# Performance work log

Measured on AMD Instinct MI355X. Metric: run time of the kernel, lower is better.

## Reference

```python
"""Hybrid bidirectional encoder trunk: DEPTH layers, each with parallel head groups (Hymba style).

Per layer (sandwich RMSNorm around every sub-layer, post-norm output added to the residual):
  x += 0.5 * post( SwiGLU_1( pre(x) ) )                      # macaron half-step FFN
  x +=       post( W_out [ A | B | C ]( pre(x) @ W_in ) )      # parallel token mixers
  x += 0.5 * post( SwiGLU_2( pre(x) ) )                      # macaron half-step FFN
  A: windowed GQA (+-128 tokens), learned per-head sink logit, shared T5 relative bias, banded blocks
  B: bidirectional HGRN2 (state expansion, lower-bounded forget gates, chunkwise), gated RMSNorm output
  C: global GQA with per-head QK-RMSNorm and 2-D axial rotary over the (t // GRID_W, t % GRID_W) grid,
     swept in 128-query blocks
Inputs: x (BATCH, SEQ, D_MODEL) float32 plus per-layer stacked weights.  Output: (BATCH, SEQ, D_MODEL).
"""
import math
import jax, jax.numpy as jnp
from jax import lax
import numpy as np

D_MODEL = 2048
BATCH = 1
SEQ = 8192
DEPTH = 4

HEAD_DIM = 64
A_HEADS = 12
A_KV_HEADS = 4
WINDOW = 128
A_BLOCK = 128
B_HEADS = 4
B_DK = 128
B_DV = 128
B_CHUNK = 16
C_HEADS = 12
C_KV_HEADS = 4
C_BLOCK = 128
ROPE_THETA = 10000.0
GRID_W = 64
REL_BUCKETS = 32
REL_MAX_DIST = 128
D_FF = 5632
EPS = 1e-6
NEG = -1e30

A_Q = A_HEADS * HEAD_DIM
A_KV = A_KV_HEADS * HEAD_DIM
B_W = B_HEADS * B_DK
B_VW = B_HEADS * B_DV
C_Q = C_HEADS * HEAD_DIM
C_KV = C_KV_HEADS * HEAD_DIM
IN_SPLITS = [A_Q, A_KV, A_KV, B_W, B_W, B_W, B_VW, B_VW, C_Q, C_KV, C_KV]
D_IN = sum(IN_SPLITS)
D_MIX = A_Q + B_VW + C_Q


def rms_norm(x, w):
    xf = x.astype(jnp.float32)
    y = xf * lax.rsqrt(jnp.mean(xf * xf, axis=-1, keepdims=True) + EPS)
    return (y * w.astype(jnp.float32)).astype(x.dtype)


def swiglu(x, wg, wu, wd):
    return (jax.nn.silu(x @ wg) * (x @ wu)) @ wd


def t5_bucket(rel):
    """Bidirectional T5 bucket of rel = key_pos - query_pos (int32)."""
    nb = REL_BUCKETS // 2
    max_exact = nb // 2
    n = jnp.abs(rel)
    nf = jnp.maximum(n, 1).astype(jnp.float32)
    large = max_exact + (jnp.log(nf / max_exact) / math.log(REL_MAX_DIST / max_exact)
                         * (nb - max_exact)).astype(jnp.int32)
    large = jnp.minimum(large, nb - 1)
    return jnp.where(rel > 0, nb, 0) + jnp.where(n < max_exact, n, large)


def axial_rope_tables(L):
    rows = L // GRID_W
    half = HEAD_DIM // 2
    inv = 1.0 / (ROPE_THETA ** (jnp.arange(0, half, 2, dtype=jnp.float32) / half))
    nf = inv.shape[0]
    row_ang = jnp.arange(rows, dtype=jnp.float32)[:, None] * inv
    col_ang = jnp.arange(GRID_W, dtype=jnp.float32)[:, None] * inv
    ang = jnp.concatenate([jnp.broadcast_to(row_ang[:, None, :], (rows, GRID_W, nf)),
                           jnp.broadcast_to(col_ang[None, :, :], (rows, GRID_W, nf))], axis=-1)
    ang = ang.reshape(L, 2 * nf)
    return jnp.cos(ang), jnp.sin(ang)


def apply_rope(x, cos, sin):
    xf = x.astype(jnp.float32).reshape(*x.shape[:-1], HEAD_DIM // 2, 2)
    x0, x1 = xf[..., 0], xf[..., 1]
    c = cos[None, :, None, :]
    s = sin[None, :, None, :]
    out = jnp.stack([x0 * c - x1 * s, x0 * s + x1 * c], axis=-1).reshape(x.shape)
    return out.astype(x.dtype)


def band_windows(t):
    B_, L = t.shape[0], t.shape[1]
    nb = L // A_BLOCK
    tp = jnp.pad(t, ((0, 0), (A_BLOCK, A_BLOCK), (0, 0), (0, 0)))
    tp = tp.reshape(B_, nb + 2, A_BLOCK, *t.shape[2:])
    return jnp.concatenate([tp[:, :-2], tp[:, 1:-1], tp[:, 2:]], axis=2)


def windowed_attention(q, k, v, sink, bias, valid):
    B_, L, _ = q.shape
    nb = L // A_BLOCK
    G = A_HEADS // A_KV_HEADS
    qb = q.reshape(B_, nb, A_BLOCK, A_KV_HEADS, G, HEAD_DIM)
    kw = band_windows(k.reshape(B_, L, A_KV_HEADS, HEAD_DIM))
    vw = band_windows(v.reshape(B_, L, A_KV_HEADS, HEAD_DIM))
    s = jnp.einsum('bnqkgd,bnskd->bnkgqs', qb, kw,
                   preferred_element_type=jnp.float32) * (HEAD_DIM ** -0.5)
    s = jnp.where(valid[None, :, None, None], s + bias, NEG)
    sink_col = jnp.broadcast_to(sink.astype(jnp.float32).reshape(A_KV_HEADS, G, 1, 1),
                                s.shape[:-1] + (1,))
    p = jax.nn.softmax(jnp.concatenate([s, sink_col], axis=-1), axis=-1)[..., :-1]
    o = jnp.einsum('bnkgqs,bnskd->bnqkgd', p.astype(v.dtype), vw)
    return o.reshape(B_, L, A_Q)


def chunked_linear_recurrence(q, k, v, log_f):
    """S_t = diag(f_t) S_{t-1} + k_t v_t^T ; o_t = S_t^T q_t, chunkwise.
    q,k,log_f: [B,L,H,DK]; v: [B,L,H,DV] -> o: [B,L,H,DV] float32."""
    B_, L, H, _ = q.shape
    n = L // B_CHUNK

    def chunks(a):
        return a.astype(jnp.float32).reshape(B_, n, B_CHUNK, H, a.shape[-1]).transpose(1, 0, 3, 2, 4)

    qc, kc, vc, gc = chunks(q), chunks(k), chunks(v), chunks(log_f)
    b = jnp.cumsum(gc, axis=-2)
    tri = jnp.tril(jnp.ones((B_CHUNK, B_CHUNK), dtype=bool))
    diff = jnp.where(tri[:, :, None], b[..., :, None, :] - b[..., None, :, :], -jnp.inf)
    att = jnp.einsum('nbhtc,nbhsc,nbhtsc->nbhts', qc, kc, jnp.exp(diff))
    intra = jnp.einsum('nbhts,nbhsv->nbhtv', att, vc)
    b_last = b[..., -1, :]
    chunk_kv = jnp.einsum('nbhsc,nbhsv->nbhcv', kc * jnp.exp(b_last[..., None, :] - b), vc)

    def step(S, inp):
        decay, kv = inp
        return decay[..., None] * S + kv, S

    S0 = jnp.zeros((B_, H, q.shape[-1], v.shape[-1]), jnp.float32)
    _, S_prev = lax.scan(step, S0, (jnp.exp(b_last), chunk_kv))
    inter = jnp.einsum('nbhtc,nbhcv->nbhtv', qc * jnp.exp(b), S_prev)
    return (intra + inter).transpose(1, 0, 3, 2, 4).reshape(B_, L, H, v.shape[-1])


def hgrn2_bidir(q_raw, zf, zb, i_raw, g_raw, lb, gnorm_w):
    B_, L, _ = q_raw.shape
    q = jax.nn.silu(q_raw).reshape(B_, L, B_HEADS, B_DK)
    v = i_raw.reshape(B_, L, B_HEADS, B_DV)

    def gates(z, lbd):
        z = z.astype(jnp.float32)
        lbd = lbd.astype(jnp.float32)
        log_f = jnp.logaddexp(jnp.log(lbd), jnp.log1p(-lbd) + jax.nn.log_sigmoid(z))
        kk = (1.0 - lbd) * jax.nn.sigmoid(-z)
        return (kk.reshape(B_, L, B_HEADS, B_DK), log_f.reshape(B_, L, B_HEADS, B_DK))

    kf, gf = gates(zf, lb[0])
    kb, gb = gates(zb, lb[1])
    o_fwd = chunked_linear_recurrence(q, kf, v, gf)
    flip = lambda a: jnp.flip(a, axis=1)
    o_bwd = flip(chunked_linear_recurrence(flip(q), flip(kb), flip(v), flip(gb)))
    o = rms_norm(o_fwd + o_bwd, gnorm_w) * jax.nn.silu(
        g_raw.astype(jnp.float32).reshape(B_, L, B_HEADS, B_DV))
    return o.reshape(B_, L, B_VW).astype(q_raw.dtype)


def axial_attention(q, k, v, qk_w, cos, sin):
    B_, L, _ = q.shape
    nb = L // C_BLOCK
    G = C_HEADS // C_KV_HEADS
    q = apply_rope(rms_norm(q.reshape(B_, L, C_HEADS, HEAD_DIM), qk_w[0]), cos, sin)
    k = apply_rope(rms_norm(k.reshape(B_, L, C_KV_HEADS, HEAD_DIM), qk_w[1]), cos, sin)
    v = v.reshape(B_, L, C_KV_HEADS, HEAD_DIM)
    qb = q.reshape(B_, nb, C_BLOCK, C_KV_HEADS, G, HEAD_DIM).transpose(1, 0, 2, 3, 4, 5)

    def block(qblk):
        s = jnp.einsum('bqkgd,bskd->bkgqs', qblk, k,
                       preferred_element_type=jnp.float32) * (HEAD_DIM ** -0.5)
        p = jax.nn.softmax(s, axis=-1)
        return jnp.einsum('bkgqs,bskd->bqkgd', p.astype(v.dtype), v)

    o = lax.map(block, qb)
    return o.transpose(1, 0, 2, 3, 4, 5).reshape(B_, L, C_Q)


def token_mix(h, w_in, w_out, sink, qk_w, lb, gnorm_w, bias, valid, cos, sin):
    proj = h @ w_in
    cuts = [int(c) for c in np.cumsum(IN_SPLITS)[:-1]]
    aq, ak, av, bq, bzf, bzb, bi, bg, cq, ck, cv = jnp.split(proj, cuts, axis=-1)
    ya = windowed_attention(aq, ak, av, sink, bias, valid)
    yb = hgrn2_bidir(bq, bzf, bzb, bi, bg, lb, gnorm_w)
    yc = axial_attention(cq, ck, cv, qk_w, cos, sin)
    return jnp.concatenate([ya, yb, yc], axis=-1) @ w_out


def setup_inputs(seed: int = 0) -> dict:
    key = jax.random.key(seed)
    ks = jax.random.split(key, 16)
    f32 = jnp.float32

    def nrm(k, shape, scale):
        return jax.random.normal(k, shape, f32) * scale

    return {
        "x": nrm(ks[0], (BATCH, SEQ, D_MODEL), 1.0),
        "w_in": nrm(ks[1], (DEPTH, D_MODEL, D_IN), D_MODEL ** -0.5),
        "w_out": nrm(ks[2], (DEPTH, D_MIX, D_MODEL), D_MIX ** -0.5),
        "ffn1_gate": nrm(ks[3], (DEPTH, D_MODEL, D_FF), D_MODEL ** -0.5),
        "ffn1_up": nrm(ks[4], (DEPTH, D_MODEL, D_FF), D_MODEL ** -0.5),
        "ffn1_down": nrm(ks[5], (DEPTH, D_FF, D_MODEL), D_FF ** -0.5),
        "ffn2_gate": nrm(ks[6], (DEPTH, D_MODEL, D_FF), D_MODEL ** -0.5),
        "ffn2_up": nrm(ks[7], (DEPTH, D_MODEL, D_FF), D_MODEL ** -0.5),
        "ffn2_down": nrm(ks[8], (DEPTH, D_FF, D_MODEL), D_FF ** -0.5),
        "norm_w": 1.0 + nrm(ks[9], (DEPTH, 6, D_MODEL), 0.02),
        "sink_logits": nrm(ks[10], (DEPTH, A_HEADS), 0.5),
        "qk_norm_w": 1.0 + nrm(ks[11], (DEPTH, 2, HEAD_DIM), 0.02),
        "hgrn_lb": nrm(ks[12], (DEPTH, 2, B_W), 0.1),
        "hgrn_norm_w": 1.0 + nrm(ks[13], (DEPTH, B_DV), 0.02),
        "rel_bias": nrm(ks[14], (REL_BUCKETS, A_HEADS), 0.1),
    }


def reference(x, w_in, w_out, ffn1_gate, ffn1_up, ffn1_down, ffn2_gate, ffn2_up, ffn2_down,
              norm_w, sink_logits, qk_norm_w, hgrn_lb, hgrn_norm_w, rel_bias):
    B_, L, _ = x.shape
    nb = L // A_BLOCK
    G = A_HEADS // A_KV_HEADS
    qi = jnp.arange(A_BLOCK)[:, None]
    sj = jnp.arange(3 * A_BLOCK)[None, :]
    rel = sj - A_BLOCK - qi
    band = jnp.abs(rel) <= WINDOW
    key_abs = (jnp.arange(nb)[:, None] - 1) * A_BLOCK + jnp.arange(3 * A_BLOCK)[None, :]
    in_range = (key_abs >= 0) & (key_abs < L)
    valid = band[None] & in_range[:, None, :]
    bias = rel_bias.astype(jnp.float32)[t5_bucket(rel)]
    bias = bias.transpose(2, 0, 1).reshape(A_KV_HEADS, G, A_BLOCK, 3 * A_BLOCK)
    cos, sin = axial_rope_tables(L)
    lb_c = jnp.cumsum(jax.nn.softmax(hgrn_lb.astype(jnp.float32), axis=0), axis=0)
    lbs = lb_c - lb_c[0:1]
    for l in range(DEPTH):
        h = rms_norm(x, norm_w[l, 0])
        x = x + 0.5 * rms_norm(swiglu(h, ffn1_gate[l], ffn1_up[l], ffn1_down[l]), norm_w[l, 1])
        h = rms_norm(x, norm_w[l, 2])
        y = token_mix(h, w_in[l], w_out[l], sink_logits[l], qk_norm_w[l], lbs[l],
                      hgrn_norm_w[l], bias, valid, cos, sin)
        x = x + rms_norm(y, norm_w[l, 3])
        h = rms_norm(x, norm_w[l, 4])
        x = x + 0.5 * rms_norm(swiglu(h, ffn2_gate[l], ffn2_up[l], ffn2_down[l]), norm_w[l, 5])
    return x
```

## Files before the change

kernel.hip:

```cpp
#include <hip/hip_runtime.h>
#include <hip/hip_bf16.h>
#include <cstdio>
#include <cstdint>
#include <cmath>
namespace pg8 {
#define PG8_LAS __attribute__((address_space(3)))
typedef unsigned short bf16_t;
typedef short bf16x8 __attribute__((ext_vector_type(8)));
typedef float f32x4 __attribute__((ext_vector_type(4)));
typedef unsigned u32x4 __attribute__((ext_vector_type(4)));
constexpr int BM = 256, BK = 64, HALF = 128, HTB = HALF * BK * 2  , STAGE_BYTES = 8 * HTB, NXCD = 8, WGM = 8;

__host__ __device__ __forceinline__ int lds_byte(int r, int c) { const int st = (r >> 4) * 2 + (c >> 5), rr = r & 15, cc = c & 31, ob = rr * 64 + cc * 2; return st * 1024 + (ob ^ (((ob >> 9) & 1) << 5)); }
__host__ __device__ __forceinline__ void stage_rc(int b, int& R, int& C) { const int st = b / 1024, sb = b % 1024, swz = sb ^ (((sb >> 9) & 1) << 5); R = (st >> 1) * 16 + swz / 64; C = (st & 1) * 32 + (swz % 64) / 2; }
__host__ __device__ __forceinline__ int perm32(int rho) { const int n = rho >> 4, i = rho & 15; return 8 * (i >> 2) + 4 * n + (i & 3); }

struct Unit { int pm, pn; };
struct Gemm { const bf16_t* A; const bf16_t* Bt; int M, N, K; };

struct StaticOrder {
    int nM, nN, nwg, G, c;
    __host__ __device__ void init(int M, int N, int G_, int c_) { nM = M / BM; nN = N / BM; nwg = nM * nN; G = G_; c = c_; }
    __host__ __device__ bool next(int i, Unit& u) const {
        const long L = (long)i * G + c; if (L >= nwg) return false;
// ... 280 lines not shown
__device__ __forceinline__ float fadd_s(float a,float b){float r;asm("v_add_f32_e32 %0, %1, %2":"=v"(r):"v"(a),"v"(b));return r;}
__device__ __forceinline__ float fsub_s(float a,float b){float r;asm("v_sub_f32_e32 %0, %1, %2":"=v"(r):"v"(a),"v"(b));return r;}
typedef float f32x2_t __attribute__((ext_vector_type(2))); typedef __bf16 bf16x2_t __attribute__((ext_vector_type(2)));
__device__ __forceinline__ unsigned cvtpk_s(float lo,float hi){f32x2_t v={lo,hi};bf16x2_t b=__builtin_convertvector(v,bf16x2_t);return __builtin_bit_cast(unsigned,b);}
#define WAIT_BAR(N) asm volatile("s_waitcnt vmcnt(" #N ") lgkmcnt(0)\n\ts_barrier":::"memory")

__device__ __forceinline__ void qkt(f32x16&p0,f32x16&p1,const char*Kslot,const bf16x8*qr,const f32x16&negm,int r32,int hi){
  const char*kb=Kslot+hi*1024+r32*16;
  #pragma unroll
  for(int d0=0;d0<4;++d0){
    const bf16x8 b0=*reinterpret_cast<const bf16x8*>(kb+d0*2048);
    const bf16x8 b1=*reinterpret_cast<const bf16x8*>(kb+d0*2048+512);
    if(d0==0){p0=__builtin_amdgcn_mfma_f32_32x32x16_bf16(b0,qr[0],negm,0,0,0);p1=__builtin_amdgcn_mfma_f32_32x32x16_bf16(b1,qr[0],negm,0,0,0);}
    else{p0=__builtin_amdgcn_mfma_f32_32x32x16_bf16(b0,qr[d0],p0,0,0,0);p1=__builtin_amdgcn_mfma_f32_32x32x16_bf16(b1,qr[d0],p1,0,0,0);}}
}
typedef __attribute__((address_space(3))) const char* lds_cptr;
typedef short v4i16_t __attribute__((ext_vector_type(4)));
__device__ __forceinline__ void kload8(bf16x8*kf,lds_cptr kp){
  kf[0]=*(const __attribute__((address_space(3))) bf16x8*)(kp);      kf[1]=*(const __attribute__((address_space(3))) bf16x8*)(kp+512);
  kf[2]=*(const __attribute__((address_space(3))) bf16x8*)(kp+2048); kf[3]=*(const __attribute__((address_space(3))) bf16x8*)(kp+2560);
  kf[4]=*(const __attribute__((address_space(3))) bf16x8*)(kp+4096); kf[5]=*(const __attribute__((address_space(3))) bf16x8*)(kp+4608);
  kf[6]=*(const __attribute__((address_space(3))) bf16x8*)(kp+6144); kf[7]=*(const __attribute__((address_space(3))) bf16x8*)(kp+6656);
}
__device__ __forceinline__ void kload2(bf16x8*kf,lds_cptr kp,int j){ kf[2*j]=*(const __attribute__((address_space(3))) bf16x8*)(kp+j*2048); kf[2*j+1]=*(const __attribute__((address_space(3))) bf16x8*)(kp+j*2048+512); }
__device__ __forceinline__ s16x4 vtr(lds_cptr p){ return __builtin_bit_cast(s16x4,__builtin_amdgcn_ds_read_tr16_b64_v4i16((__attribute__((address_space(3))) v4i16_t*)p)); }
__device__ __forceinline__ float rowmax(const f32x16&p0,const f32x16&p1){
  float a=max3f(p0[0],p0[1],p1[0]),b=max3f(p0[2],p0[3],p1[1]);a=max3f(a,p1[2],p1[3]);
  #pragma unroll
  for(int r=4;r<16;r+=4){a=max3f(a,p0[r],p0[r+1]);b=max3f(b,p0[r+2],p0[r+3]);a=max3f(a,p1[r],p1[r+1]);b=max3f(b,p1[r+2],p1[r+3]);}
  const float m=max2f(a,b);
  auto rr=__builtin_amdgcn_permlane32_swap(__float_as_uint(m),__float_as_uint(m),false,false);
  return max2f(__uint_as_float(rr[0]),__uint_as_float(rr[1]));
}
__device__ __forceinline__ void pv(f32x16*o,int vb,bf16x8 pa0,bf16x8 pa1,bf16x8 pa2,bf16x8 pa3){
  #pragma unroll
  for(int d0=0;d0<2;++d0){s16x4 lo[4],hi[4];
    #pragma unroll
    for(int ks=0;ks<4;++ks){
      asm volatile("ds_read_b64_tr_b16 %0,%1 offset:%c2":"=&v"(lo[ks]):"v"(vb),"i"(d0*4096+ks*1024):"memory");
      asm volatile("ds_read_b64_tr_b16 %0,%1 offset:%c2":"=&v"(hi[ks]):"v"(vb),"i"(d0*4096+ks*1024+512):"memory");}
    asm volatile("s_waitcnt lgkmcnt(0)":::"memory");SBAR();
    #define PK(k) (bf16x8){lo[k][0],lo[k][1],lo[k][2],lo[k][3],hi[k][0],hi[k][1],hi[k][2],hi[k][3]}
    o[d0]=__builtin_amdgcn_mfma_f32_32x32x16_bf16(pa0,PK(0),o[d0],0,0,0);
    o[d0]=__builtin_amdgcn_mfma_f32_32x32x16_bf16(pa1,PK(1),o[d0],0,0,0);
    o[d0]=__builtin_amdgcn_mfma_f32_32x32x16_bf16(pa2,PK(2),o[d0],0,0,0);
    o[d0]=__builtin_amdgcn_mfma_f32_32x32x16_bf16(pa3,PK(3),o[d0],0,0,0);
    #undef PK
  }
}

#ifndef ATTN_STORE16
#define ATTN_STORE16(p,v) (*(u32x4*)(p)=(v))
#endif
template<int THRL,int QP,int KP,int OP,int MODE> __device__ __forceinline__ void attn_unit(int q0,int NT,const bf16*Qh,const bf16*__restrict__ Kh,const bf16*__restrict__ Vh,bf16*Oh,char*shm,const float*tbg=nullptr,float sink2=0.f,int kb0=0){
  int tid_l=threadIdx.x; asm volatile("":"+v"(tid_l)); const int tid=tid_l,lane=tid&63,r32=lane&31,hi=lane>>5; const int wid=__builtin_amdgcn_readfirstlane(tid>>6);
  __attribute__((address_space(3))) float* tblL=(__attribute__((address_space(3))) float*)((__attribute__((address_space(3))) char*)shm+LDS_TB);
  if constexpr(MODE==1){ if(tid<257)tblL[tid]=tbg[tid]; }

  const bf16*Qw=Qh+(long)(q0+wid*QBLK)*QP;

  const unsigned lds0=(unsigned)(uintptr_t)shm;
  float*wsf=(float*)(shm+LDS_WS)+wid*64;
  const bf16*ksrc=Kh+(long)lane*KP+wid*8;
  const bf16*vsrc=Vh+(long)(16*(wid&3)+(lane>>2))*KP+(wid>>2)*32+(lane&3)*8;
  const unsigned kdst=lds0+LDS_K+wid*1024, vdst=lds0+LDS_V+wid*1024;
  #define DMA_K(t,slot) glds16(ksrc+(long)(t)*KVBLK*KP,(unsigned)__builtin_amdgcn_readfirstlane(kdst+(slot)))
  #define DMA_V(t,slot) glds16(vsrc+(long)(t)*KVBLK*KP,(unsigned)__builtin_amdgcn_readfirstlane(vdst+(slot)))
  const int vb0=(int)(lds0+LDS_V)+((lane>>4)&1)*32+(lane&3)*8+(4*hi+((lane&15)>>2))*64;
  const char*Kbase=shm+LDS_K; bf16x8 kf[8];
  const lds_cptr shm3=(lds_cptr)shm; const lds_cptr kp0=shm3+LDS_K+hi*1024+r32*16; const lds_cptr vp0=shm3+LDS_V+((lane>>4)&1)*32+(lane&3)*8+(4*hi+((lane&15)>>2))*64;

  DMA_K(0,0);DMA_V(0,0);DMA_K(1,SLOTB);
  bf16x8 qr[4];
  #pragma unroll
  for(int d0=0;d0<4;++d0)qr[d0]=*reinterpret_cast<const bf16x8*>(&Qw[(long)r32*QP+d0*16+hi*8]);
  float mhat=0.f,l_reg=0.f;f32x16 o[2];o[0]=f32x16{};o[1]=f32x16{};f32x16 negm=f32x16{};asm volatile("":"+v"(negm));
  const int qrel=wid*QBLK+r32; const int qabs=q0+qrel;
  #define CMASK(P0,P1,t) wmask<MODE>(P0,P1,kb0+(t)*64,qabs,hi,tblL)
  bool resc=false;
  #define START(P0,P1) do{ float rm=rowmax(P0,P1); if constexpr(MODE==1) rm=__builtin_fmaxf(rm,sink2); resc=false; \
    { const float dl=rm; mhat=fadd_s(mhat,dl); \
      _Pragma("unroll") for(int r=0;r<16;++r){P0[r]=fsub_s(P0[r],dl);P1[r]=fsub_s(P1[r],dl);} \
      _Pragma("unroll") for(int r=0;r<16;++r)negm[r]=-mhat; asm volatile("":"+v"(negm)); } \
    _Pragma("unroll") for(int r=0;r<16;++r)P0[r]=__builtin_amdgcn_exp2f(P0[r]); }while(0)
  #define RESC() do{ if(resc){ asm volatile("s_waitcnt lgkmcnt(0)":::"memory"); \
      _Pragma("unroll") for(int d_=0;d_<2;++d_) _Pragma("unroll") for(int r=0;r<16;++r)o[d_][r]*=wsf[crow(r,hi)]; } }while(0)
  f32x16 pA0,pA1,pB0,pB1;
  int sl_prev=0,sl_cur=0,sl_next=SLOTB;
  #define ROT() do{sl_prev=sl_cur;sl_cur=sl_next;sl_next=(sl_next==(NSLOT-1)*SLOTB)?0:sl_next+SLOTB;}while(0)
  DMA_K(2,2*SLOTB);
  WAIT_BAR(3);
  qkt(pA0,pA1,Kbase,qr,negm,r32,hi);asm volatile("s_nop 15\n\ts_nop 7":"+v"(pA0),"+v"(pA1));CMASK(pA0,pA1,0);
  START(pA0,pA1);
  _Pragma("unroll") for(int r=0;r<16;++r)pA1[r]=__builtin_amdgcn_exp2f(pA1[r]);
  WAIT_BAR(0);
  DMA_K(3,0);DMA_V(1,SLOTB);
  ROT();
  kload8(kf,kp0+sl_cur);
  WAIT_BAR(2);
  s16x4 vlo[8],vhi[8]; u32x4 pw0,pw1,pw2,pw3;
  #define PKW(P,B) cvtpk_s(P[B],P[B+1])
  #define PAF(k) __builtin_bit_cast(bf16x8,pw##k)
  #define VFR(i) (bf16x8){vlo[i][0],vlo[i][1],vlo[i][2],vlo[i][3],vhi[i][0],vhi[i][1],vhi[i][2],vhi[i][3]}
  #define PIN(x) asm volatile("":"+v"(x))
  #define MX3(a,b,c) __builtin_fmaxf(__builtin_fmaxf((a),(b)),(c))
  #define GAPA(MF,A0,A1,A2,A3,W0,W1,PW) do{ MF; sacc+=A0; sacc+=A1; sacc+=A2; sacc+=A3; PIN(sacc); W0; W1; PIN(PW); SBAR(); }while(0)
  #define EX(v) __builtin_amdgcn_exp2f(v)
// ... 14 lines not shown
    l_reg+=sacc; \
    if(GK){DMA_K((t)+3,sl_cur);} if(GV){DMA_V((t)+1,sl_next);} \
    CMASK(C0,C1,t); \
    { float a=MX3(C0[0],C0[1],C1[0]),b=MX3(C0[2],C0[3],C1[1]); a=MX3(a,C1[2],C1[3]); \
      _Pragma("unroll") for(int r=4;r<16;r+=4){a=MX3(a,C0[r],C0[r+1]);b=MX3(b,C0[r+2],C0[r+3]);a=MX3(a,C1[r],C1[r+1]);b=MX3(b,C1[r+2],C1[r+3]);} \
      float rm=__builtin_fmaxf(a,b); { auto rr=__builtin_amdgcn_permlane32_swap(__float_as_uint(rm),__float_as_uint(rm),false,false); rm=__builtin_fmaxf(__uint_as_float(rr[0]),__uint_as_float(rr[1])); } \
      resc=false; \
      if(__builtin_expect(__any(rm>(float)THRL),0)){ const float dl=__builtin_fmaxf(rm,0.f); mhat+=dl; \
        _Pragma("unroll") for(int r=0;r<16;++r){C0[r]-=dl;C1[r]-=dl;} \
        _Pragma("unroll") for(int r=0;r<16;++r)negm[r]=-mhat; asm volatile("":"+v"(negm)); \
        const float f=__builtin_amdgcn_exp2f(-dl); l_reg*=f; if(hi==0)wsf[r32]=f; resc=true; } } \
    SBAR(); \
    GAPB(o[0]=__builtin_amdgcn_mfma_f32_32x32x16_bf16(PAF(0),VFR(0),o[0],0,0,0), C0,0); \
    GAPB(o[1]=__builtin_amdgcn_mfma_f32_32x32x16_bf16(PAF(0),VFR(4),o[1],0,0,0), C0,4); \
    KRD(GL,0); GAPB(o[0]=__builtin_amdgcn_mfma_f32_32x32x16_bf16(PAF(1),VFR(1),o[0],0,0,0), C0,8); \
    KRD(GL,1); GAPB(o[1]=__builtin_amdgcn_mfma_f32_32x32x16_bf16(PAF(1),VFR(5),o[1],0,0,0), C0,12); \
    KRD(GL,2); GAPB(o[0]=__builtin_amdgcn_mfma_f32_32x32x16_bf16(PAF(2),VFR(2),o[0],0,0,0), C1,0); \
    KRD(GL,3); GAPB(o[1]=__builtin_amdgcn_mfma_f32_32x32x16_bf16(PAF(2),VFR(6),o[1],0,0,0), C1,4); \
    GAPB(o[0]=__builtin_amdgcn_mfma_f32_32x32x16_bf16(PAF(3),VFR(3),o[0],0,0,0), C1,8); \
    GAPB(o[1]=__builtin_amdgcn_mfma_f32_32x32x16_bf16(PAF(3),VFR(7),o[1],0,0,0), C1,12); \
    }while(0)
  int t=1;
  #undef CMASK
  #define CMASK(P0,P1,t) wmask<MODE>(P0,P1,kb0+(t)*64,qabs,hi,tblL)
  for(;t+5<NT;t+=2){
    STEP(pB0,pB1,pA0,pA1,t,true,true,true);     WAIT_BAR(2); RESC(); ROT();
    STEP(pA0,pA1,pB0,pB1,t+1,true,true,true);   WAIT_BAR(2); RESC(); ROT();
  }
  #undef CMASK
  #define CMASK(P0,P1,t) wmask<MODE>(P0,P1,kb0+(t)*64,qabs,hi,tblL)
  #define ENDW(tt) do{ if((tt)+3<NT){WAIT_BAR(2);} else if((tt)+2<NT){WAIT_BAR(1);} else {WAIT_BAR(0);} }while(0)
  for(;t+1<NT;t+=2){
    STEP(pB0,pB1,pA0,pA1,t,(t+3<NT),(t+1<NT),(t+1<NT));       ENDW(t);   RESC(); ROT();
    STEP(pA0,pA1,pB0,pB1,t+1,(t+4<NT),(t+2<NT),(t+2<NT));     ENDW(t+1); RESC(); ROT();
  }
  STEP(pB0,pB1,pA0,pA1,NT-1,false,false,false); RESC();
  { float sacc=pB0[0]+pB0[1]; _Pragma("unroll") for(int r=2;r<16;++r)sacc+=pB0[r]; _Pragma("unroll") for(int r=0;r<16;++r)sacc+=pB1[r]; l_reg+=sacc;
    pw0=(u32x4){PKW(pB0,0),PKW(pB0,2),PKW(pB0,4),PKW(pB0,6)};pw1=(u32x4){PKW(pB0,8),PKW(pB0,10),PKW(pB0,12),PKW(pB0,14)};pw2=(u32x4){PKW(pB1,0),PKW(pB1,2),PKW(pB1,4),PKW(pB1,6)};pw3=(u32x4){PKW(pB1,8),PKW(pB1,10),PKW(pB1,12),PKW(pB1,14)};
    SBAR(); pv(o,vb0+sl_cur,PAF(0),PAF(1),PAF(2),PAF(3)); }
  #undef PKW
  #undef PAF
  #undef VFR
  #undef PIN
  #undef MX3
  #undef GAPA
  #undef GAPB
  #undef EX
  #undef VRD
  #undef KRD
  #undef STEP
  #undef ENDW
  {auto rr=__builtin_amdgcn_permlane32_swap(__float_as_uint(l_reg),__float_as_uint(l_reg),false,false);l_reg=__uint_as_float(rr[0])+__uint_as_float(rr[1]);}
  if constexpr(MODE==1) l_reg+=__builtin_amdgcn_exp2f(sink2-mhat);
  if(hi==0)wsf[32+r32]=l_reg;asm volatile("s_waitcnt lgkmcnt(0)":::"memory");
  float rli[16];
  #pragma unroll
  for(int r=0;r<16;++r)rli[r]=__builtin_amdgcn_rcpf(wsf[32+crow(r,hi)]);
  bf16*Ow=Oh+(long)(q0+wid*QBLK)*OP;
  { bf16*stg=(bf16*)(shm+LDS_OST)+wid*2048;
    #pragma unroll
    for(int r=0;r<16;++r){const int orow=crow(r,hi);
      #pragma unroll
      for(int d0=0;d0<2;++d0)stg[orow*64+d0*32+r32]=__float2bfloat16(o[d0][r]*rli[r]);}
    asm volatile("s_waitcnt lgkmcnt(0)":::"memory");
    #pragma unroll
    for(int i=0;i<4;++i){const int row=i*8+(lane>>3),ch=lane&7; const u32x4 v=*(const u32x4*)(stg+row*64+ch*8); ATTN_STORE16(Ow+(long)row*OP+ch*8,v);} }
  asm volatile("s_waitcnt lgkmcnt(0)\n\ts_barrier":::"memory");
  #undef DMA_K
  #undef DMA_V
  #undef CMASK
  #undef START
  #undef RESC
  #undef ROT
}
constexpr int ATTN_LDS_BYTES=LDS_BYTES+1056;
#undef SBAR
#undef WAIT_BAR
}

namespace hg {
typedef short s16x4 __attribute__((ext_vector_type(4)));
typedef short s16x8 __attribute__((ext_vector_type(8)));
typedef float f32x4 __attribute__((ext_vector_type(4)));
typedef unsigned u32x4 __attribute__((ext_vector_type(4)));
typedef unsigned u32x2 __attribute__((ext_vector_type(2)));
#define HG_LAS __attribute__((address_space(3)))
constexpr int T = 8192, SEG = 128, NSEG = 64, HW = 512;
constexpr int PV = 272;
typedef float f32x2_t __attribute__((ext_vector_type(2))); typedef __bf16 bf16x2_t __attribute__((ext_vector_type(2)));
__device__ __forceinline__ unsigned pk(float lo, float hi) { f32x2_t v = {lo, hi}; bf16x2_t b = __builtin_convertvector(v, bf16x2_t); return __builtin_bit_cast(unsigned, b); }
#define HG_DPP_ADD(v, ctrl) v += __builtin_bit_cast(float, __builtin_amdgcn_update_dpp(0, __builtin_bit_cast(int, v), ctrl, 0xF, 0xF, true))
__device__ __forceinline__ float row16_sum(float v) { HG_DPP_ADD(v, 0xB1); HG_DPP_ADD(v, 0x4E); HG_DPP_ADD(v, 0x124); HG_DPP_ADD(v, 0x128); return v; }

__device__ __forceinline__ void pass1(int G, int bid, const float* FF, const float* KF, const float* FB, const float* KB, const float* BI, float* P, float* Dg, HG_LAS unsigned char* lds) {
    int tid_l = threadIdx.x; asm volatile("" : "+v"(tid_l));
    const int tid = tid_l, lane = tid & 63, w = __builtin_amdgcn_readfirstlane(tid >> 6), l16 = lane & 15, g = lane >> 4, c = tid & 127, qt = tid >> 7;
    constexpr int VT = 0, KT = 128 * PV, TQ = 3 * 128 * PV;
    for (int u = bid; u < 4 * NSEG; u += G) {
        const int h = u >> 6, seg = u & 63, tok0 = seg * SEG;
        const size_t ub = (size_t)tok0 * HW + h * 128; const int lo = 32 * qt * HW + c;
        {
            const float* vb = BI + ub;
#pragma unroll
            for (int jj = 0; jj < 4; ++jj) { float x[8];
#pragma unroll
                for (int j = 0; j < 8; ++j) x[j] = (vb + (8 * jj + j) * HW)[lo];
                u32x4 o; o.x = pk(x[0], x[1]); o.y = pk(x[2], x[3]); o.z = pk(x[4], x[5]); o.w = pk(x[6], x[7]);
                *(HG_LAS u32x4*)(lds + VT + c * PV + (32 * qt + 8 * jj) * 2) = o; }
        }
        float kw0[32], kw1[32];
        {
            float f[32];
#pragma unroll
            for (int j = 0; j < 32; ++j) { f[j] = (FF + ub + j * HW)[lo]; kw0[j] = (KF + ub + j * HW)[lo]; }
            float run = 1.f;
#pragma unroll
            for (int j = 31; j >= 0; --j) { kw0[j] *= run; run *= f[j]; }
            *(HG_LAS float*)(lds + TQ + (0 * 4 + qt) * 512 + c * 4) = run;
        }
// ... 144 lines not shown
            }
        }
#pragma unroll
        for (int cg = 0; cg < 8; ++cg)
#pragma unroll
            for (int r = 0; r < 4; ++r) { const float s = row16_sum(O[cg][r] * O[cg][r]); if (l16 == 0) *(HG_LAS float*)(lds + NRM + w * 512 + (16 * cg + 4 * g + r) * 4) = s; }
        __syncthreads();
        if (tid < 128) { float s = 0.f;
#pragma unroll
            for (int ww = 0; ww < 8; ++ww) s += *(HG_LAS float*)(lds + NRM + ww * 512 + tid * 4);
            *(HG_LAS float*)(lds + RSTD + tid * 4) = 1.0f / sqrtf(s * (1.0f / 128.0f) + 1e-6f); }
        __syncthreads();
        {
            const float gw = gnw[16 * w + l16];
            const float* sgb = SGt + (size_t)tok0 * HW + h * 128 + 16 * w; const int slo = 4 * g * HW + l16;
            unsigned short* mb = MIX + (size_t)tok0 * 2048 + 768 + h * 128 + 16 * w; const int mlo = 4 * g * 2048 + l16;
            asm volatile("" ::: "memory");
#pragma unroll
            for (int cg = 0; cg < 8; ++cg) { const f32x4 rs = *(const HG_LAS f32x4*)(lds + RSTD + (16 * cg + 4 * g) * 4);
#pragma unroll
                for (int r = 0; r < 4; ++r) {
                    const float y = O[cg][r] * rs[r] * gw * (sgb + (16 * cg + r) * HW)[slo];
                    (mb + (16 * cg + r) * 2048)[mlo] = (unsigned short)(pk(y, 0.f) & 0xffffu); } }
        }
        __syncthreads();
    }
}
#undef HG_DPP_ADD
}

constexpr int NWAVES = 8;
#ifndef MK_SPLIT
#define MK_SPLIT 0
#endif
constexpr int S = 8192, DM = 2048, DFF = 5632, DIN = 5120, NL = 4;
constexpr int NGU = 2 * DFF;
constexpr float EPS = 1e-6f;
constexpr size_t MiB = 1u << 20;
constexpr size_t WS_CTL = 0, CTL_ZERO_BYTES = 1 * MiB;
constexpr size_t WS_TAB = 1 * MiB;
constexpr size_t TAB_RT = 0, TAB_CT = 16384, TAB_TB = 24576, TAB_LB = 40960;
constexpr size_t WS_W = 2 * MiB;
constexpr size_t W_GU1 = 0, W_DN1 = 44 * MiB, W_WIN = 66 * MiB, W_WOUT = 86 * MiB, W_GU2 = 94 * MiB, W_DN2 = 138 * MiB, W_LAYER = 160 * MiB;
constexpr size_t WS_X = WS_W + NL * W_LAYER;
constexpr size_t WS_Y = WS_X + 64 * MiB;
constexpr size_t WS_H = WS_Y + 64 * MiB;
constexpr size_t WS_ACT = WS_H + 32 * MiB;
constexpr size_t WS_MIX = WS_ACT + 88 * MiB;
constexpr size_t WS_AQ = WS_MIX + 32 * MiB, WS_AK = WS_AQ + 12 * MiB, WS_AV = WS_AK + 4 * MiB, WS_CQ = WS_AV + 4 * MiB, WS_CK = WS_CQ + 12 * MiB, WS_CV = WS_CK + 4 * MiB;
constexpr size_t WS_B = WS_CV + 4 * MiB;
constexpr size_t BSZ = 16 * MiB;
constexpr size_t WS_SS = WS_B + 9 * BSZ;
constexpr size_t WS_DG = WS_SS + 32 * MiB;
constexpr size_t WS_END = WS_DG + 1 * MiB;
constexpr int CW_BAR = 4096;
constexpr int RING_OFF = 0, RING_BYTES = 131072;
constexpr int LDSCTL_OFF = RING_BYTES, MISC_OFF = LDSCTL_OFF + 320;
constexpr int LDS_BYTES = 147456;

#define GAS __attribute__((address_space(1)))
#define LAS __attribute__((address_space(3)))
typedef unsigned short bf16;
typedef unsigned v4u __attribute__((ext_vector_type(4)));
typedef unsigned v2u __attribute__((ext_vector_type(2)));
typedef float f32x4 __attribute__((ext_vector_type(4)));
typedef GAS unsigned gu32;
#define RLX_AGENT __ATOMIC_RELAXED, __HIP_MEMORY_SCOPE_AGENT
#define LDS_WAIT() asm volatile("s_waitcnt lgkmcnt(0)" ::: "memory")
#define VM_WAIT() asm volatile("s_waitcnt vmcnt(0)" ::: "memory")
__device__ __forceinline__ unsigned f2bf(float f) { unsigned u = __builtin_bit_cast(unsigned, f); return (u + 0x7fffu + ((u >> 16) & 1u)) >> 16; }
__device__ __forceinline__ unsigned pk2(float lo, float hi) { return f2bf(lo) | (f2bf(hi) << 16); }
__device__ __forceinline__ float bf2f(bf16 b) { return __uint_as_float((unsigned)b << 16); }

#define XB_TMO      128
#define XB_XCNT(j)  (256  + 64 * (j))
#define XB_XSUB(j)  (1280 + 64 * (j))
#define XB_XGEN(j)  (2304 + 64 * (j))
#define XB_TOP      3328
#define XB_TOPGEN   3392
#define XCD_BAR_WORDS 3456
#define XB_SPIN_CAP (1u << 18)

__device__ __forceinline__ unsigned xb_ld(unsigned* p)              { return __hip_atomic_load(p, __ATOMIC_RELAXED, __HIP_MEMORY_SCOPE_AGENT); }
__device__ __forceinline__ unsigned xb_add(unsigned* p, unsigned v) { return __hip_atomic_fetch_add(p, v, __ATOMIC_RELAXED, __HIP_MEMORY_SCOPE_AGENT); }
__device__ __forceinline__ unsigned xb_xcc_id() { return (unsigned)__builtin_amdgcn_s_getreg((3 << 11) | 20) & 0xFu; }
#define XB_SPIN(cond, bar) do { unsigned _sp = 0; while (cond) { __builtin_amdgcn_s_sleep(1); \
    if ((++_sp & 255u) == 0u) { if (xb_ld(&(bar)[XB_TMO])) break; if (_sp > XB_SPIN_CAP) { atomicAdd(&(bar)[XB_TMO], 1u); break; } } } } while (0)

struct XcdBarrier {
    unsigned* bar; unsigned x;
    volatile LAS unsigned* st;
};

__device__ __forceinline__ XcdBarrier xcd_barrier_post(unsigned* bar, volatile LAS unsigned* st) {
    XcdBarrier b; b.bar = bar; b.x = xb_xcc_id(); b.st = st;
    if (threadIdx.x == 0) (void)xb_add(&bar[XB_XCNT(b.x)], 1u);
    return b;
}
__device__ __forceinline__ void xcd_barrier_complete(unsigned* bar, unsigned x, unsigned& nloc, unsigned& nx) {
    const unsigned G = gridDim.x * gridDim.y * gridDim.z;
    unsigned sum, cnt, mine, sp = 0u;
    for (;;) {
        sum = 0u; cnt = 0u; mine = 0u;
#pragma unroll
        for (unsigned j = 0; j < 16; ++j) { const unsigned c = xb_ld(&bar[XB_XCNT(j)]); sum += c; cnt += (c > 0u) ? 1u : 0u; mine = (j == x) ? c : mine; }
        if (sum == G) break;
        __builtin_amdgcn_s_sleep(1);
// ... 169 lines not shown
            const float* hg_lb = INP(12); const float* rel_b = INP(14);
            const int gid = F.vcu * (NWAVES * 64) + F.tid;
            if (gid < 3072) {
                const int pos = gid >> 4, j = gid & 15; const int p = pos < 128 ? pos : pos - 128;
                const float inv = 1.0f / exp2f((float)j * (1.0f / 16.0f) * 13.287712379549449f);
                const float ang = (float)p * inv;
                double rev = (double)ang * 0.15915494309189535; rev -= rint(rev); const float rv = (float)rev;
                float* dst = (pos < 128 ? rtab + pos * 32 : ctab + p * 32) + 2 * j;
                dst[0] = __builtin_amdgcn_cosf(rv); dst[1] = __builtin_amdgcn_sinf(rv);
            }
            if (gid < 12 * 257) { const int h = gid / 257, r = gid - h * 257; tbt[h * 260 + r] = rel_b[t5_bucket(r - 128) * 12 + h] * pg8::LOG2E; }
            if (gid < 1024) {
                float v[NL], mx = -INFINITY;
#pragma unroll
                for (int l = 0; l < NL; ++l) { v[l] = hg_lb[l * 1024 + gid]; mx = fmaxf(mx, v[l]); }
                float sum = 0.f;
#pragma unroll
                for (int l = 0; l < NL; ++l) { v[l] = __expf(v[l] - mx); sum += v[l]; }
                float c = 0.f; lbs[gid] = 0.f;
#pragma unroll
                for (int l = 1; l < NL; ++l) { c += v[l] / sum; lbs[l * 1024 + gid] = c; }
            }
        }
        row_first(F, INP(0), (float*)(ws + WS_X), (bf16*)(ws + WS_H), INP(9));
    }
    PH_END;

    for (int l = 0; l < NL; ++l) {
        if (PH_ON) { unsigned char* ws = WSL(); const unsigned char* wl = ws + WS_W + (size_t)l * W_LAYER;
            pg8::Gemm g{(const bf16*)(ws + WS_H), (const bf16*)(wl + W_GU1), S, NGU, DM}; pg8::StaticOrder so; so.init(S, NGU, GRD(), BID());
            pg8::EpiSwiGLU E{(bf16*)(ws + WS_ACT), DFF}; pg8::gemm_phase<pg8::EpiSwiGLU, pg8::StaticOrder, true, true>(F0.lds + RING_OFF, g, so, E); }
        PH_END;
        if (PH_ON) { unsigned char* ws = WSL(); const unsigned char* wl = ws + WS_W + (size_t)l * W_LAYER;
            pg8::Gemm g{(const bf16*)(ws + WS_ACT), (const bf16*)(wl + W_DN1), S, DM, DFF}; pg8::StaticOrder so; so.init(S, DM, GRD(), BID());
            pg8::EpiF32 E{(float*)(ws + WS_Y), DM}; pg8::gemm_phase<pg8::EpiF32, pg8::StaticOrder, true, true>(F0.lds + RING_OFF, g, so, E); }
        PH_END;
        if (PH_ON) { PHASE_FRAME(); unsigned char* ws = WSL(); const float* nw = INP(9) + (size_t)l * 6 * DM;
            row_phase(F, (float*)(ws + WS_X), (float*)(ws + WS_Y), (float*)(ws + WS_X), (bf16*)(ws + WS_H), nw + 1 * DM, nw + 2 * DM, 0.5f); }
        PH_END;
        if (PH_ON) { unsigned char* ws = WSL(); const unsigned char* wl = ws + WS_W + (size_t)l * W_LAYER;
            pg8::Gemm g{(const bf16*)(ws + WS_H), (const bf16*)(wl + W_WIN), S, DIN, DM}; pg8::StaticOrder so; so.init(S, DIN, GRD(), BID());
            float* Bb = (float*)(ws + WS_B); constexpr size_t BE = BSZ / 4;
            pg8::EpiWin E{(bf16*)(ws + WS_AQ), (bf16*)(ws + WS_AK), (bf16*)(ws + WS_AV), (bf16*)(ws + WS_CQ), (bf16*)(ws + WS_CK), (bf16*)(ws + WS_CV),
                          Bb, Bb + BE, Bb + 2 * BE, Bb + 3 * BE, Bb + 4 * BE, Bb + 5 * BE, Bb + 6 * BE,
                          (const float*)(ws + WS_TAB + TAB_LB) + l * 1024, INP(11) + l * 128, (const float*)(ws + WS_TAB + TAB_RT), (const float*)(ws + WS_TAB + TAB_CT)};
            pg8::gemm_phase<pg8::EpiWin, pg8::StaticOrder, true, true>(F0.lds + RING_OFF, g, so, E); }
        PH_END;
        if (PH_ON) {
            { unsigned char* ws = WSL(); float* Bb = (float*)(ws + WS_B); constexpr size_t BE = BSZ / 4;
              hg::pass1(GRD(), BID(), Bb + 2 * BE, Bb + BE, Bb + 4 * BE, Bb + 3 * BE, Bb + 5 * BE, Bb + 7 * BE, (float*)(ws + WS_DG), F0.lds + RING_OFF); }
            { unsigned char* ws = WSL();
              const attn_body::bf16* CQ = (const attn_body::bf16*)(ws + WS_CQ); const attn_body::bf16* CK = (const attn_body::bf16*)(ws + WS_CK); const attn_body::bf16* CV = (const attn_body::bf16*)(ws + WS_CV);
              attn_body::bf16* MIXo = (attn_body::bf16*)(ws + WS_MIX);
              const int gA = GRD(); for (int u = BID(); u < 384; u += gA) { const int h = u >> 5, qb = u & 31, kvh = h / 3;
                attn_body::attn_unit<8, 768, 256, 2048, 0>(qb * 256, S / 64, CQ + h * 64, CK + kvh * 64, CV + kvh * 64, MIXo + 1280 + h * 64, (char*)lds + RING_OFF); } }
            { unsigned char* ws = WSL();
              const attn_body::bf16* AQp = (const attn_body::bf16*)(ws + WS_AQ); const attn_body::bf16* AKp = (const attn_body::bf16*)(ws + WS_AK); const attn_body::bf16* AVp = (const attn_body::bf16*)(ws + WS_AV);
              attn_body::bf16* MIXo = (attn_body::bf16*)(ws + WS_MIX); const float* tbp = (const float*)(ws + WS_TAB + TAB_TB); const float* skp = INP(10) + l * 12;
              const int gB = GRD(); for (int u = BID(); u < 384; u += gB) { const int h = u >> 5, qb = u & 31, kvh = h / 3;
                const int t_lo = qb * 4 - 2 < 0 ? 0 : qb * 4 - 2, t_hi = qb * 4 + 6 > S / 64 ? S / 64 : qb * 4 + 6;
                attn_body::attn_unit<8, 768, 256, 2048, 1>(qb * 256, t_hi - t_lo, AQp + h * 64, AKp + kvh * 64 + (size_t)t_lo * 64 * 256, AVp + kvh * 64 + (size_t)t_lo * 64 * 256, MIXo + h * 64, (char*)lds + RING_OFF,
                                                           tbp + h * 260, skp[h] * pg8::LOG2E, t_lo * 64); } }
        }
        PH_END;
        if (PH_ON) { unsigned char* ws = WSL(); hg::scan(GRD(), ({ int v_ = F0.vcu; asm volatile("" : "+s"(v_)); v_; }), (const float*)(ws + WS_B + 7 * BSZ), (const float*)(ws + WS_DG), (float*)(ws + WS_SS)); }
        PH_END;
        if (PH_ON) { unsigned char* ws = WSL(); float* Bb = (float*)(ws + WS_B); constexpr size_t BE = BSZ / 4;
            hg::pass2(GRD(), BID(), Bb, Bb + BE, Bb + 2 * BE, Bb + 3 * BE, Bb + 4 * BE, Bb + 5 * BE, Bb + 6 * BE, (const float*)(ws + WS_SS), INP(13) + l * 128, (bf16*)(ws + WS_MIX), F0.lds + RING_OFF); }
        PH_END;
        if (PH_ON) { unsigned char* ws = WSL(); const unsigned char* wl = ws + WS_W + (size_t)l * W_LAYER;
            pg8::Gemm g{(const bf16*)(ws + WS_MIX), (const bf16*)(wl + W_WOUT), S, DM, DM}; pg8::StaticOrder so; so.init(S, DM, GRD(), BID());
            pg8::EpiF32 E{(float*)(ws + WS_Y), DM}; pg8::gemm_phase<pg8::EpiF32, pg8::StaticOrder, true, true>(F0.lds + RING_OFF, g, so, E); }
        PH_END;
        if (PH_ON) { PHASE_FRAME(); unsigned char* ws = WSL(); const float* nw = INP(9) + (size_t)l * 6 * DM;
            row_phase(F, (float*)(ws + WS_X), (float*)(ws + WS_Y), (float*)(ws + WS_X), (bf16*)(ws + WS_H), nw + 3 * DM, nw + 4 * DM, 1.0f); }
        PH_END;
        if (PH_ON) { unsigned char* ws = WSL(); const unsigned char* wl = ws + WS_W + (size_t)l * W_LAYER;
            pg8::Gemm g{(const bf16*)(ws + WS_H), (const bf16*)(wl + W_GU2), S, NGU, DM}; pg8::StaticOrder so; so.init(S, NGU, GRD(), BID());
            pg8::EpiSwiGLU E{(bf16*)(ws + WS_ACT), DFF}; pg8::gemm_phase<pg8::EpiSwiGLU, pg8::StaticOrder, true, true>(F0.lds + RING_OFF, g, so, E); }
        PH_END;
        if (PH_ON) { unsigned char* ws = WSL(); const unsigned char* wl = ws + WS_W + (size_t)l * W_LAYER;
            pg8::Gemm g{(const bf16*)(ws + WS_ACT), (const bf16*)(wl + W_DN2), S, DM, DFF}; pg8::StaticOrder so; so.init(S, DM, GRD(), BID());
            pg8::EpiF32 E{(float*)(ws + WS_Y), DM}; pg8::gemm_phase<pg8::EpiF32, pg8::StaticOrder, true, true>(F0.lds + RING_OFF, g, so, E); }
        PH_END;
        if (PH_ON) { PHASE_FRAME(); unsigned char* ws = WSL(); const float* nw = INP(9) + (size_t)l * 6 * DM; const bool lastl = (l == NL - 1);
            row_phase(F, (float*)(ws + WS_X), (float*)(ws + WS_Y), lastl ? (float*)(GAS float*)args.out : (float*)(ws + WS_X), lastl ? (bf16*)nullptr : (bf16*)(ws + WS_H), nw + 5 * DM, nw + 6 * DM, 0.5f); }
        PH_END;
    }
#undef PH_ON
#undef PH_END
}
constexpr int N_PHASES = 1 + NL * 12;

extern "C" void kernel_launch(void* const* d_in, const int* in_sizes, int n_in, void* d_out, int out_size, void* d_ws, size_t ws_size, hipStream_t stream) {
    static int grid = 0;
    if (grid == 0) {
        if (n_in != 15 || in_sizes[0] != S * DM || out_size != S * DM || ws_size < WS_END) { fprintf(stderr, "kernel_launch: unexpected shapes / workspace (n_in %d, in0 %d, out %d, ws %zu < %zu); nothing launched\n", n_in, n_in > 0 ? in_sizes[0] : -1, out_size, ws_size, (size_t)WS_END); grid = -1; return; }
        int dev = 0, cus = 0, per_cu = 0;
        if (hipGetDevice(&dev) != hipSuccess || hipDeviceGetAttribute(&cus, hipDeviceAttributeMultiprocessorCount, dev) != hipSuccess) { grid = -1; return; }
        if (hipFuncSetAttribute((const void*)fwd, hipFuncAttributeMaxDynamicSharedMemorySize, LDS_BYTES) != hipSuccess) { fprintf(stderr, "kernel_launch: hipFuncSetAttribute failed\n"); grid = -1; return; }
        if (hipOccupancyMaxActiveBlocksPerMultiprocessor(&per_cu, (const void*)fwd, NWAVES * 64, LDS_BYTES) != hipSuccess || per_cu < 1)
            fprintf(stderr, "kernel_launch: note: occupancy query reports %d workgroups per CU\n", per_cu);
        (void)hipGetLastError();
        grid = cus;
    }
    if (grid < 0) return;
    if (hipMemsetAsync((char*)d_ws + WS_CTL, 0, CTL_ZERO_BYTES, stream) != hipSuccess) { fprintf(stderr, "kernel_launch: memset failed\n"); return; }
    Args a{};
    for (int i = 0; i < 15; ++i) a.in[i] = (const float*)d_in[i];
    a.out = (float*)d_out; a.ws = (unsigned char*)d_ws;
#if MK_SPLIT
    for (int p = 0; p < N_PHASES; ++p) { a.ph_lo = p; a.ph_hi = p + 1; hipLaunchKernelGGL(fwd, dim3(grid), dim3(NWAVES * 64), LDS_BYTES, stream, a); }
#else
    a.ph_lo = 0; a.ph_hi = N_PHASES;
    hipLaunchKernelGGL(fwd, dim3(grid), dim3(NWAVES * 64), LDS_BYTES, stream, a);
#endif
    const hipError_t le = hipPeekAtLastError();
    if (le != hipSuccess) fprintf(stderr, "kernel_launch: launch failed: %s\n", hipGetErrorName(le));
}
```

Measured before the change: 7.364 ms.

## Split tail global-attention units across key halves with deferred merge

When the persistent grid has 256 blocks, the 384 global-attention units no longer run as 1.5 waves. Each block runs one full unit, and the remaining 128 units are split into two key-halves (split-K), one per block. The partial outputs are written to a new fp32 workspace along with running max and sum. They are merged and normalized to bf16 at the start of the HGRN pass2 phase, which removes the tail imbalance of the attention phase. The cost is extra fp32 partial writes and reads plus merge work, added onto the pass2 phase.

Result: no change. 7.247 ms (-1.6%).

```diff
diff --git a/kernel.hip b/kernel.hip
--- a/kernel.hip
+++ b/kernel.hip
@@ -356,7 +356,7 @@
 #ifndef ATTN_STORE16
 #define ATTN_STORE16(p,v) (*(u32x4*)(p)=(v))
 #endif
-template<int THRL,int QP,int KP,int OP,int MODE> __device__ __forceinline__ void attn_unit(int q0,int NT,const bf16*Qh,const bf16*__restrict__ Kh,const bf16*__restrict__ Vh,bf16*Oh,char*shm,const float*tbg=nullptr,float sink2=0.f,int kb0=0){
+template<int THRL,int QP,int KP,int OP,int MODE,bool PART=false> __device__ __forceinline__ void attn_unit(int q0,int NT,const bf16*Qh,const bf16*__restrict__ Kh,const bf16*__restrict__ Vh,bf16*Oh,char*shm,const float*tbg=nullptr,float sink2=0.f,int kb0=0,float*Po=nullptr,float*Pml=nullptr){
   int tid_l=threadIdx.x; asm volatile("":"+v"(tid_l)); const int tid=tid_l,lane=tid&63,r32=lane&31,hi=lane>>5; const int wid=__builtin_amdgcn_readfirstlane(tid>>6);
   __attribute__((address_space(3))) float* tblL=(__attribute__((address_space(3))) float*)((__attribute__((address_space(3))) char*)shm+LDS_TB);
   if constexpr(MODE==1){ if(tid<257)tblL[tid]=tbg[tid]; }
@@ -477,6 +477,12 @@
   #undef ENDW
   {auto rr=__builtin_amdgcn_permlane32_swap(__float_as_uint(l_reg),__float_as_uint(l_reg),false,false);l_reg=__uint_as_float(rr[0])+__uint_as_float(rr[1]);}
   if constexpr(MODE==1) l_reg+=__builtin_amdgcn_exp2f(sink2-mhat);
+  if constexpr(PART){
+    if(hi==0){ Pml[(wid*QBLK+r32)*2]=mhat; Pml[(wid*QBLK+r32)*2+1]=l_reg; }
+    float*Pw=Po+(long)(wid*QBLK)*64+r32;
+    #pragma unroll
+    for(int r=0;r<16;++r){ Pw[crow(r,hi)*64]=o[0][r]; Pw[crow(r,hi)*64+32]=o[1][r]; }
+  } else {
   if(hi==0)wsf[32+r32]=l_reg;asm volatile("s_waitcnt lgkmcnt(0)":::"memory");
   float rli[16];
   #pragma unroll
@@ -490,6 +496,7 @@
     asm volatile("s_waitcnt lgkmcnt(0)":::"memory");
     #pragma unroll
     for(int i=0;i<4;++i){const int row=i*8+(lane>>3),ch=lane&7; const u32x4 v=*(const u32x4*)(stg+row*64+ch*8); ATTN_STORE16(Ow+(long)row*OP+ch*8,v);} }
+  }
   asm volatile("s_waitcnt lgkmcnt(0)\n\ts_barrier":::"memory");
   #undef DMA_K
   #undef DMA_V
@@ -740,7 +747,9 @@
 constexpr size_t BSZ = 16 * MiB;
 constexpr size_t WS_SS = WS_B + 9 * BSZ;
 constexpr size_t WS_DG = WS_SS + 32 * MiB;
-constexpr size_t WS_END = WS_DG + 1 * MiB;
+constexpr size_t WS_PO = WS_DG + 1 * MiB;
+constexpr size_t WS_PML = WS_PO + 16 * MiB;
+constexpr size_t WS_END = WS_PML + 1 * MiB;
 constexpr int CW_BAR = 4096;
 constexpr int RING_OFF = 0, RING_BYTES = 131072;
 constexpr int LDSCTL_OFF = RING_BYTES, MISC_OFF = LDSCTL_OFF + 320;
@@ -1016,8 +1025,18 @@
             { unsigned char* ws = WSL();
               const attn_body::bf16* CQ = (const attn_body::bf16*)(ws + WS_CQ); const attn_body::bf16* CK = (const attn_body::bf16*)(ws + WS_CK); const attn_body::bf16* CV = (const attn_body::bf16*)(ws + WS_CV);
               attn_body::bf16* MIXo = (attn_body::bf16*)(ws + WS_MIX);
-              const int gA = GRD(); for (int u = BID(); u < 384; u += gA) { const int h = u >> 5, qb = u & 31, kvh = h / 3;
-                attn_body::attn_unit<8, 768, 256, 2048, 0>(qb * 256, S / 64, CQ + h * 64, CK + kvh * 64, CV + kvh * 64, MIXo + 1280 + h * 64, (char*)lds + RING_OFF); } }
+              const int gA = GRD(), bA = BID();
+              if (gA == 256) {
+                { const int u = bA, h = u >> 5, qb = u & 31, kvh = h / 3;
+                  attn_body::attn_unit<8, 768, 256, 2048, 0>(qb * 256, S / 64, CQ + h * 64, CK + kvh * 64, CV + kvh * 64, MIXo + 1280 + h * 64, (char*)lds + RING_OFF); }
+                { const int su = bA >> 1, half = bA & 1, u = 256 + su, h = u >> 5, qb = u & 31, kvh = h / 3;
+                  float* po = (float*)(ws + WS_PO) + ((size_t)su * 2 + half) * 16384; float* pml = (float*)(ws + WS_PML) + ((size_t)su * 2 + half) * 512;
+                  attn_body::attn_unit<8, 768, 256, 2048, 0, true>(qb * 256, S / 128, CQ + h * 64, CK + kvh * 64 + (size_t)half * 4096 * 256, CV + kvh * 64 + (size_t)half * 4096 * 256, MIXo, (char*)lds + RING_OFF,
+                                                                  nullptr, 0.f, 0, po, pml); }
+              } else {
+                for (int u = bA; u < 384; u += gA) { const int h = u >> 5, qb = u & 31, kvh = h / 3;
+                  attn_body::attn_unit<8, 768, 256, 2048, 0>(qb * 256, S / 64, CQ + h * 64, CK + kvh * 64, CV + kvh * 64, MIXo + 1280 + h * 64, (char*)lds + RING_OFF); }
+              } }
             { unsigned char* ws = WSL();
               const attn_body::bf16* AQp = (const attn_body::bf16*)(ws + WS_AQ); const attn_body::bf16* AKp = (const attn_body::bf16*)(ws + WS_AK); const attn_body::bf16* AVp = (const attn_body::bf16*)(ws + WS_AV);
               attn_body::bf16* MIXo = (attn_body::bf16*)(ws + WS_MIX); const float* tbp = (const float*)(ws + WS_TAB + TAB_TB); const float* skp = INP(10) + l * 12;
@@ -1030,6 +1049,19 @@
         if (PH_ON) { unsigned char* ws = WSL(); hg::scan(GRD(), ({ int v_ = F0.vcu; asm volatile("" : "+s"(v_)); v_; }), (const float*)(ws + WS_B + 7 * BSZ), (const float*)(ws + WS_DG), (float*)(ws + WS_SS)); }
         PH_END;
         if (PH_ON) { unsigned char* ws = WSL(); float* Bb = (float*)(ws + WS_B); constexpr size_t BE = BSZ / 4;
+            if (GRD() == 256) {
+                int t_ = threadIdx.x; asm volatile("" : "+v"(t_)); const int bM = BID(), su = bM >> 1, u = 256 + su, h = u >> 5, qb = u & 31;
+                const int row = 128 * (bM & 1) + (t_ >> 2), c0 = (t_ & 3) * 16;
+                const float* p0 = (const float*)(ws + WS_PO) + ((size_t)su * 2) * 16384 + row * 64 + c0; const float* p1 = p0 + 16384;
+                const float* ml0 = (const float*)(ws + WS_PML) + ((size_t)su * 2) * 512 + row * 2; const float* ml1 = ml0 + 512;
+                const float m0 = ml0[0], l0 = ml0[1], m1 = ml1[0], l1 = ml1[1], mm = fmaxf(m0, m1), w0 = __builtin_amdgcn_exp2f(m0 - mm), w1 = __builtin_amdgcn_exp2f(m1 - mm);
+                const float inv = 1.0f / (l0 * w0 + l1 * w1), a0 = w0 * inv, a1 = w1 * inv;
+                bf16* op = (bf16*)(ws + WS_MIX) + (size_t)(qb * 256 + row) * 2048 + 1280 + h * 64 + c0;
+#pragma unroll
+                for (int j = 0; j < 2; ++j) { const f32x4 x0 = *(const f32x4*)(p0 + 8 * j), x1 = *(const f32x4*)(p0 + 8 * j + 4), y0 = *(const f32x4*)(p1 + 8 * j), y1 = *(const f32x4*)(p1 + 8 * j + 4);
+                    const f32x4 r0 = x0 * a0 + y0 * a1, r1 = x1 * a0 + y1 * a1; v4u o; o.x = pk2(r0.x, r0.y); o.y = pk2(r0.z, r0.w); o.z = pk2(r1.x, r1.y); o.w = pk2(r1.z, r1.w);
+                    *(v4u*)(op + 8 * j) = o; }
+            }
             hg::pass2(GRD(), BID(), Bb, Bb + BE, Bb + 2 * BE, Bb + 3 * BE, Bb + 4 * BE, Bb + 5 * BE, Bb + 6 * BE, (const float*)(ws + WS_SS), INP(13) + l * 128, (bf16*)(ws + WS_MIX), F0.lds + RING_OFF); }
         PH_END;
         if (PH_ON) { unsigned char* ws = WSL(); const unsigned char* wl = ws + WS_W + (size_t)l * W_LAYER;
```
